# Kernel tuning notes

Hardware: AMD Instinct MI355X
Metric: run time of the kernel (lower is better)

## Reference

```python
import numpy as np
import jax
import jax.numpy as jnp
from jax import lax

D_MODEL = 1024
BATCH = 16
SEQ = 2048
DEPTH = 2

GRID_W = 64
CTX_LEN = 256

NA_HEADS = 8
NA_HEAD_DIM = 64
NA_WIDTH = NA_HEADS * NA_HEAD_DIM
NA_KH = 8
NA_KW = 16
NA_QB = 16
NA_BAND = 32
NA_NCB = GRID_W // NA_QB
LRU_WIDTH = 512
LRU_BLOCKS = 8
LRU_BLOCK = LRU_WIDTH // LRU_BLOCKS
LRU_CONV = 4
LRU_CONV_LEFT = 2
LRU_C = 8.0
SC_WIDTH = D_MODEL
SC_K = 3
D_FF = 2816
FFN_RES = 0.5
N_SUB = 3
N_MOD = 3 * N_SUB
ALPHA = (2.0 * DEPTH) ** 0.25
BETA = (8.0 * DEPTH) ** -0.25
LN_EPS = 1e-5
NEG_INF = -1e30

N_EVEN = (DEPTH + 1) // 2
N_ODD = DEPTH // 2
MIX0_IN = 3 * NA_WIDTH + 2 * LRU_WIDTH
MIX0_OUT = NA_WIDTH + LRU_WIDTH


def layer_norm(h, g, b):
    hf = h.astype(jnp.float32)
    mu = jnp.mean(hf, axis=-1, keepdims=True)
    var = jnp.mean(jnp.square(hf - mu), axis=-1, keepdims=True)
    return ((hf - mu) * lax.rsqrt(var + LN_EPS)).astype(h.dtype) * g + b


def modulate(h, m, k):
    return h * (1 + m[..., 3 * k + 1, :]) + m[..., 3 * k, :]


def post_norm_residual(h, y, m, k, g, b, res_w):
    return layer_norm(ALPHA * h + res_w * m[..., 3 * k + 2, :] * y, g, b)


def swiglu(h, w1, w3, w2):
    return (jax.nn.silu(h @ w1) * (h @ w3)) @ w2


def depthwise_conv(h, w, left):
    k, ch = w.shape
    return lax.conv_general_dilated(
        h, w[:, None, :].astype(h.dtype), (1,), [(left, k - 1 - left)],
        dimension_numbers=('NWC', 'WIO', 'NWC'), feature_group_count=ch)


def _na_column_tables():
    j = np.arange(NA_NCB)[:, None, None]
    u = np.arange(NA_QB)[None, :, None]
    v = np.arange(NA_BAND)[None, None, :]
    band = np.clip(NA_QB * np.arange(NA_NCB) - NA_KW // 2, 0, GRID_W - NA_BAND)
    q_col = NA_QB * j + u
    k_col = band[:, None, None] + v
    start = np.clip(q_col - NA_KW // 2, 0, GRID_W - NA_KW)
    mask = (k_col >= start) & (k_col < start + NA_KW)
    col_idx = np.clip(k_col - q_col + NA_KW - 1, 0, 2 * NA_KW - 2)
    return [int(s) for s in band], mask, col_idx


def neighbourhood_attention(q, k, v, k_ctx, v_ctx, rpb):
    bsz, n, nh, hd = q.shape
    rows = n // GRID_W
    kh = min(NA_KH, rows)
    nk = kh * NA_BAND
    bands, col_mask, col_idx = _na_column_tables()
    mask = np.broadcast_to(col_mask[:, :, None, :], (NA_NCB, NA_QB, kh, NA_BAND)).reshape(NA_NCB, NA_QB, nk)
    scale = hd ** -0.5
    qg = q.reshape(bsz, rows, NA_NCB, NA_QB, nh, hd)
    kg = k.reshape(bsz, rows, GRID_W, nh, hd)
    vg = v.reshape(bsz, rows, GRID_W, nh, hd)
    rpb_f = rpb.astype(jnp.float32)

    def gather_bands(t_rows):
        t = jnp.stack([t_rows[:, :, s:s + NA_BAND] for s in bands], axis=1)
        return t.reshape(bsz, NA_NCB, nk, nh, hd)

    def row_block(r):
        r0 = jnp.clip(r - kh // 2, 0, rows - kh)
        kb = gather_bands(lax.dynamic_slice_in_dim(kg, r0, kh, axis=1))
        vb = gather_bands(lax.dynamic_slice_in_dim(vg, r0, kh, axis=1))
        qr = lax.dynamic_index_in_dim(qg, r, axis=1, keepdims=False)
        s_loc = jnp.einsum('bjqhd,bjkhd->bhjqk', qr, kb, preferred_element_type=jnp.float32) * scale
        s_ctx = jnp.einsum('bjqhd,bchd->bhjqc', qr, k_ctx, preferred_element_type=jnp.float32) * scale
        row_off = r0 + jnp.arange(kh) - r + NA_KH - 1
        bias = rpb_f[:, row_off][:, :, col_idx]
        bias = bias.transpose(0, 2, 3, 1, 4).reshape(nh, NA_NCB, NA_QB, nk)
        s_loc = jnp.where(mask, s_loc + bias, NEG_INF)
        p = jax.nn.softmax(jnp.concatenate([s_loc, s_ctx], axis=-1), axis=-1).astype(v.dtype)
        return (jnp.einsum('bhjqk,bjkhd->bjqhd', p[..., :nk], vb)
                + jnp.einsum('bhjqc,bchd->bjqhd', p[..., nk:], v_ctx))

    out = lax.map(row_block, jnp.arange(rows))
    return jnp.moveaxis(out, 0, 1).reshape(bsz, n, nh * hd)


def context_attention(q, k, v):
    bsz, n, nh, hd = q.shape
    s = jnp.einsum('bqhd,bkhd->bhqk', q, k, preferred_element_type=jnp.float32) * hd ** -0.5
    p = jax.nn.softmax(s, axis=-1).astype(v.dtype)
    return jnp.einsum('bhqk,bkhd->bqhd', p, v).reshape(bsz, n, nh * hd)


def rglru_coeffs(xc, w_a, b_a, w_x, b_x, lam):
    bsz, n, rw = xc.shape
    xb = xc.reshape(bsz, n, LRU_BLOCKS, LRU_BLOCK)
    gate_r = jax.nn.sigmoid((jnp.einsum('bsnk,nkj->bsnj', xb, w_a).reshape(bsz, n, rw) + b_a).astype(jnp.float32))
    gate_i = jax.nn.sigmoid((jnp.einsum('bsnk,nkj->bsnj', xb, w_x).reshape(bsz, n, rw) + b_x).astype(jnp.float32))
    log_a = LRU_C * gate_r * jax.nn.log_sigmoid(lam.astype(jnp.float32))
    a = jnp.exp(log_a)
    b = jnp.sqrt(-jnp.expm1(2.0 * log_a)) * (gate_i * xc.astype(jnp.float32))
    return a, b


def linear_scan(a, b, h0):
    def combine(left, right):
        return left[0] * right[0], right[0] * left[1] + right[1]
    a_cum, h = lax.associative_scan(combine, (a, b), axis=1)
    return h + a_cum * h0[:, None, :]


def rglru_bidirectional(xc, w_a, b_a, w_x, b_x, lam, h0_fwd, h0_bwd):
    a_f, b_f = rglru_coeffs(xc, w_a[0], b_a[0], w_x[0], b_x[0], lam[0])
    a_b, b_b = rglru_coeffs(xc, w_a[1], b_a[1], w_x[1], b_x[1], lam[1])
    h_f = linear_scan(a_f, b_f, h0_fwd)
    h_b = linear_scan(a_b[:, ::-1], b_b[:, ::-1], h0_bwd)[:, ::-1]
    return (h_f + h_b).astype(xc.dtype), h_f[:, -1], h_b[:, 0]


def even_mixer(z, z_ctx, w_in, rpb, conv_w, conv_b, w_a, b_a, w_x, b_x, lam, w_out, with_ctx_out):
    cuts = [NA_WIDTH, 2 * NA_WIDTH, 3 * NA_WIDTH, 3 * NA_WIDTH + LRU_WIDTH]

    def project(t):
        bsz, n, _ = t.shape
        q, k, v, xr, gr = jnp.split(t @ w_in, cuts, axis=-1)
        hs = (bsz, n, NA_HEADS, NA_HEAD_DIM)
        xr = depthwise_conv(xr, conv_w, LRU_CONV_LEFT) + conv_b
        return q.reshape(hs), k.reshape(hs), v.reshape(hs), xr, gr

    qc, kc, vc, xc, gc = project(z_ctx)
    q, k, v, xl, gl = project(z)
    zeros = jnp.zeros((z.shape[0], LRU_WIDTH), jnp.float32)
    y_c, hf_ctx, hb_ctx = rglru_bidirectional(xc, w_a, b_a, w_x, b_x, lam, zeros, zeros)
    y_l, _, _ = rglru_bidirectional(xl, w_a, b_a, w_x, b_x, lam, hf_ctx, hb_ctx)
    na = neighbourhood_attention(q, k, v, kc, vc, rpb)
    out = jnp.concatenate([na, y_l * jax.nn.gelu(gl)], axis=-1) @ w_out
    out_ctx = None
    if with_ctx_out:
        ca = context_attention(qc, kc, vc)
        out_ctx = jnp.concatenate([ca, y_c * jax.nn.gelu(gc)], axis=-1) @ w_out
    return out, out_ctx


def short_conv_mixer(z, w_in, conv_w, w_out):
    gate_b, gate_c, xv = jnp.split(z @ w_in, 3, axis=-1)
    return (gate_b * depthwise_conv(gate_c * xv, conv_w, 1)) @ w_out


def setup_inputs(seed: int = 0) -> dict:
    key = jax.random.key(seed)
    ks = jax.random.split(key, 24)
    f32 = jnp.float32
    D = D_MODEL

    def nrm(k, shape, s):
        return jax.random.normal(k, shape, f32) * s

    u = jax.random.uniform(ks[19], (N_EVEN, 2, LRU_WIDTH), f32, 0.9, 0.999)
    s = u ** (1.0 / LRU_C)
    return {
        'x': nrm(ks[0], (BATCH, SEQ, D), 1.0),
        'c': nrm(ks[1], (BATCH, D), 1.0),
        'ctx': nrm(ks[2], (BATCH, CTX_LEN, D), 1.0),
        'c_ctx': nrm(ks[3], (D,), 1.0),
        'mod_w': nrm(ks[4], (DEPTH, D, N_MOD * D), 0.5 * D ** -0.5),
        'mod_b': nrm(ks[5], (DEPTH, N_MOD * D), 0.02),
        'ln_g': 1.0 + nrm(ks[6], (DEPTH, N_SUB, D), 0.02),
        'ln_b': nrm(ks[7], (DEPTH, N_SUB, D), 0.02),
        'ffn_w1': nrm(ks[8], (DEPTH, 2, D, D_FF), D ** -0.5),
        'ffn_w3': nrm(ks[9], (DEPTH, 2, D, D_FF), D ** -0.5),
        'ffn_w2': nrm(ks[10], (DEPTH, 2, D_FF, D), BETA * D_FF ** -0.5),
        'mix0_w_in': nrm(ks[11], (N_EVEN, D, MIX0_IN), D ** -0.5),
        'na_rpb': nrm(ks[12], (N_EVEN, NA_HEADS, 2 * NA_KH - 1, 2 * NA_KW - 1), 0.1),
        'lru_conv_w': nrm(ks[13], (N_EVEN, LRU_CONV, LRU_WIDTH), LRU_CONV ** -0.5),
        'lru_conv_b': nrm(ks[14], (N_EVEN, LRU_WIDTH), 0.02),
        'lru_w_a': nrm(ks[15], (N_EVEN, 2, LRU_BLOCKS, LRU_BLOCK, LRU_BLOCK), LRU_BLOCK ** -0.5),
        'lru_b_a': nrm(ks[16], (N_EVEN, 2, LRU_WIDTH), 0.02),
        'lru_w_x': nrm(ks[17], (N_EVEN, 2, LRU_BLOCKS, LRU_BLOCK, LRU_BLOCK), LRU_BLOCK ** -0.5),
        'lru_b_x': nrm(ks[18], (N_EVEN, 2, LRU_WIDTH), 0.02),
        'lru_lambda': jnp.log(s) - jnp.log1p(-s),
        'mix0_w_out': nrm(ks[20], (N_EVEN, MIX0_OUT, D), BETA * MIX0_OUT ** -0.5),
        'mix1_w_in': nrm(ks[21], (N_ODD, D, 3 * SC_WIDTH), D ** -0.5),
        'sconv_w': nrm(ks[22], (N_ODD, SC_K, SC_WIDTH), SC_K ** -0.5),
        'mix1_w_out': nrm(ks[23], (N_ODD, SC_WIDTH, D), BETA * SC_WIDTH ** -0.5),
    }


def reference(x, c, ctx, c_ctx, mod_w, mod_b, ln_g, ln_b, ffn_w1, ffn_w3, ffn_w2,
              mix0_w_in, na_rpb, lru_conv_w, lru_conv_b, lru_w_a, lru_b_a, lru_w_x, lru_b_x,
              lru_lambda, mix0_w_out, mix1_w_in, sconv_w, mix1_w_out):
    h = x
    hc = ctx
    cond = jax.nn.silu(c)
    cond_ctx = jax.nn.silu(c_ctx)
    for layer in range(DEPTH):
        even = layer % 2 == 0
        ctx_next = layer < DEPTH - 1
        ctx_here = ctx_next or even
        m = (cond @ mod_w[layer] + mod_b[layer]).reshape(-1, 1, N_MOD, D_MODEL)
        mc = (cond_ctx @ mod_w[layer] + mod_b[layer]).reshape(N_MOD, D_MODEL)
# ... rest of the reference not shown
```

## Files before the change

kernel.hip:

```cpp
#include <hip/hip_runtime.h>
#include <hip/hip_cooperative_groups.h>
#include <cstdio>
#include <cstdint>
namespace cg = cooperative_groups;
namespace pg8 {
#define PG8_LAS __attribute__((address_space(3)))
typedef unsigned short bf16_t;
typedef short bf16x8 __attribute__((ext_vector_type(8)));
typedef float f32x4 __attribute__((ext_vector_type(4)));
typedef unsigned u32x4 __attribute__((ext_vector_type(4)));
constexpr int BM = 256, BK = 64, HALF = 128, HTB = HALF * BK * 2  , STAGE_BYTES = 8 * HTB, NXCD = 8, WGM = 8;

__host__ __device__ __forceinline__ int lds_byte(int r, int c) { const int st = (r >> 4) * 2 + (c >> 5), rr = r & 15, cc = c & 31, ob = rr * 64 + cc * 2; return st * 1024 + (ob ^ (((ob >> 9) & 1) << 5)); }
__host__ __device__ __forceinline__ void stage_rc(int b, int& R, int& C) { const int st = b / 1024, sb = b % 1024, swz = sb ^ (((sb >> 9) & 1) << 5); R = (st >> 1) * 16 + swz / 64; C = (st & 1) * 32 + (swz % 64) / 2; }
__host__ __device__ __forceinline__ int perm32(int rho) { const int n = rho >> 4, i = rho & 15; return 8 * (i >> 2) + 4 * n + (i & 3); }

struct Unit { int pm, pn; };
struct Gemm { const bf16_t* A; const bf16_t* Bt; int M, N, K; };

struct StaticOrder {
    int nM, nN, nwg, G, c;
    __host__ __device__ void init(int M, int N, int G_, int c_) { nM = M / BM; nN = N / BM; nwg = nM * nN; G = G_; c = c_; }
    __host__ __device__ bool next(int i, Unit& u) const {
        const long L = (long)i * G + c; if (L >= nwg) return false;
// ... 125 lines not shown
            PG8_LDB(B1, 1, 1); PG8_STAGE(PG8_SB(1, 0), b3, voffB);
            PG8_BAR; PG8_WAIT_L(0); PG8_MMA(0, 1, At, B1); PG8_BAR;
            PG8_LDA(At, 1, 1); PG8_STAGE(PG8_SA(1, 0), a3, voffA);
            PG8_BAR; PG8_WAIT_L(0); PG8_MMA(1, 0, At, B0); PG8_BAR; PG8_SCHED;
            PG8_STAGE(PG8_SB(1, 1), b3 + hstep, voffB);
            PG8_WAIT_V(6); PG8_BAR; PG8_MMA(1, 1, At, B1); PG8_BAR;
            }
        }
        if constexpr (ALIGN_EPI) { if (wr == 0) PG8_BAR; }
        if constexpr (!Epi::AFTER_DRAIN) { E(acc, cur, wr, wc, fr, fq); S.done(cur); }
        if (!has_next) break;
#pragma unroll
        for (int a = 0; a < 2; ++a)
#pragma unroll
            for (int b = 0; b < 2; ++b)
#pragma unroll
                for (int m = 0; m < 4; ++m)
#pragma unroll
                    for (int n = 0; n < 2; ++n) acc[a][b][m][n] = (f32x4){0.f, 0.f, 0.f, 0.f};
        cur = nxt; cA = nA; cB = nB; ++ui;
        if constexpr (ALIGN_EPI) { if (wr == 1) PG8_BAR; }
    }
    PG8_WAIT_V(0);
    if constexpr (!ALIGN_EPI) { if (wr == 0) PG8_BAR; }
    PG8_BAR;
    if constexpr (Epi::AFTER_DRAIN) { E.fused(acc, cur, wr, wc, fr, fq, lds, wid, lane); S.done(cur); }
#undef PG8_SA
#undef PG8_SB
#undef PG8_STAGE
#undef PG8_LDA
#undef PG8_LDB
#undef PG8_MMA
#undef PG8_WAIT_V
#undef PG8_WAIT_L
#undef PG8_BAR
#undef PG8_SCHED
}
}

namespace pg8 {
__device__ __forceinline__ float silu_f(float x) { return x * __builtin_amdgcn_rcpf(1.0f + __expf(-x)); }
struct EpiSwiGLU {
    static constexpr bool PERM = true, AFTER_DRAIN = false;
    bf16_t* U; int ldc;
    __device__ __forceinline__ void operator()(const f32x4 (&acc)[2][2][4][2], const Unit& u, int wr, int wc, int fr, int fq) const {
        const int row0 = u.pm * BM + wr * 64 + fr; const int col0 = u.pn * HALF + wc * 32 + 8 * fq;
#pragma unroll
        for (int ai = 0; ai < 2; ++ai)
#pragma unroll
            for (int m = 0; m < 4; ++m) {
                bf16_t* rowp = U + (size_t)(row0 + ai * HALF + m * 16) * ldc + col0;
                const f32x4 a0 = acc[ai][0][m][0], a1 = acc[ai][0][m][1], g0 = acc[ai][1][m][0], g1 = acc[ai][1][m][1];
                u32x4 w;
                w.x = cvt_pk_bf16(silu_f(a0[0]) * g0[0], silu_f(a0[1]) * g0[1]); w.y = cvt_pk_bf16(silu_f(a0[2]) * g0[2], silu_f(a0[3]) * g0[3]);
                w.z = cvt_pk_bf16(silu_f(a1[0]) * g1[0], silu_f(a1[1]) * g1[1]); w.w = cvt_pk_bf16(silu_f(a1[2]) * g1[2], silu_f(a1[3]) * g1[3]);
                *(u32x4*)rowp = w;
            }
    }
};
struct EpiResid {
    static constexpr bool PERM = true, AFTER_DRAIN = false;
    const float* hin_lat; const float* hin_ctx; float* out_lat; float* out_ctx; const float* gate; float coef; float alpha;
    __device__ __forceinline__ void operator()(const f32x4 (&acc)[2][2][4][2], const Unit& u, int wr, int wc, int fr, int fq) const {
        const bool lat = u.pm < 128;
        const int rbase = (lat ? u.pm : u.pm - 128) * BM + wr * 64 + fr;
        const float* hin = lat ? hin_lat : hin_ctx; float* out = lat ? out_lat : out_ctx;
        const float* gv = gate + (size_t)(lat ? (u.pm >> 3) : 16) * 9216;
        const int col0 = u.pn * BM + wc * 32 + 8 * fq;
        f32x4 g4[2][2];
#pragma unroll
        for (int bj = 0; bj < 2; ++bj)
#pragma unroll
            for (int n = 0; n < 2; ++n) g4[bj][n] = *(const f32x4*)(gv + col0 + bj * HALF + 4 * n) * coef;
#pragma unroll
        for (int ai = 0; ai < 2; ++ai)
#pragma unroll
            for (int m = 0; m < 4; ++m) {
                const size_t off = (size_t)(rbase + ai * HALF + m * 16) * 1024 + col0;
#pragma unroll
                for (int bj = 0; bj < 2; ++bj)
#pragma unroll
                    for (int n = 0; n < 2; ++n) {
                        const f32x4 h4 = *(const f32x4*)(hin + off + bj * HALF + 4 * n);
                        *(f32x4*)(out + off + bj * HALF + 4 * n) = h4 * alpha + g4[bj][n] * acc[ai][bj][m][n];
                    }
            }
    }
};
struct EpiAny {
    static constexpr bool PERM = true, AFTER_DRAIN = false;
    int kind; EpiSwiGLU sw; EpiResid rs;
    __device__ __forceinline__ void operator()(const f32x4 (&acc)[2][2][4][2], const Unit& u, int wr, int wc, int fr, int fq) const {
        if (kind == 0) sw(acc, u, wr, wc, fr, fq);
        else if (kind == 1) rs(acc, u, wr, wc, fr, fq);
        else {
            const int row0 = u.pm * BM + wr * 64 + fr; const int col0 = u.pn * BM + wc * 32 + 8 * fq;
#pragma unroll
            for (int ai = 0; ai < 2; ++ai)
#pragma unroll
                for (int m = 0; m < 4; ++m) {
                    bf16_t* rowp = sw.U + (size_t)(row0 + ai * HALF + m * 16) * sw.ldc + col0;
#pragma unroll
                    for (int bj = 0; bj < 2; ++bj) {
                        const f32x4 v0 = acc[ai][bj][m][0], v1 = acc[ai][bj][m][1];
                        u32x4 w; w.x = cvt_pk_bf16(v0[0], v0[1]); w.y = cvt_pk_bf16(v0[2], v0[3]); w.z = cvt_pk_bf16(v1[0], v1[1]); w.w = cvt_pk_bf16(v1[2], v1[3]);
                        *(u32x4*)(rowp + bj * HALF) = w;
                    }
                }
        }
    }
};
}

#define LAS __attribute__((address_space(3)))
typedef unsigned short bf16;
typedef unsigned v4u __attribute__((ext_vector_type(4)));
typedef unsigned v2u __attribute__((ext_vector_type(2)));
typedef float f32x4 __attribute__((ext_vector_type(4)));
typedef short bf16x8 __attribute__((ext_vector_type(8)));
typedef short s16x4 __attribute__((ext_vector_type(4)));

constexpr int D = 1024, NB = 16, SEQ = 2048, CTXL = 256, DFF = 2816;
constexpr int ML = NB * SEQ, MC = NB * CTXL, MT = ML + MC;
constexpr int MODW = 9 * D;
constexpr int PW0 = 2560, PW1 = 3072;
constexpr float ALPHA = 1.4142135623730951f;
constexpr float LN_EPS = 1e-5f;
constexpr int LDS_BYTES = 147456;
constexpr size_t MiB = 1u << 20;
constexpr size_t WS_MODV = 1 * MiB, WS_HC = 4 * MiB, WS_W13 = 20 * MiB, WS_W2T = 64 * MiB, WS_WIN0 = 86 * MiB, WS_WOUT0 = 91 * MiB, WS_WIN1 = 93 * MiB, WS_WOUT1 = 99 * MiB;
constexpr size_t WS_A = 104 * MiB, WS_U = 176 * MiB, WS_HF = 376 * MiB, WS_END = 440 * MiB;
constexpr size_t W13_BYTES = 11 * MiB, W2T_BYTES = (size_t)1024 * 2816 * 2;

enum { PH_PROLOGUE = 0, PH_LN = 1, PH_UP = 2, PH_RES = 3, PH_BF16 = 4, PH_MIX0 = 5, PH_SCONV = 6 };
struct Phase { int type, M, N, K; const void* a; const void* b; void* o0; void* o1; const void* p0; const void* p1; const void* p2; const void* p3; float f0; int i0; };
struct Args { const float* in[24]; float* out; unsigned char* ws; Phase ph[24]; int nph; int pad; };

__device__ __forceinline__ unsigned f2bf(float f) { unsigned u = __builtin_bit_cast(unsigned, f); return (u + 0x7fffu + ((u >> 16) & 1u)) >> 16; }
__device__ __forceinline__ unsigned pk2(float lo, float hi) { return f2bf(lo) | (f2bf(hi) << 16); }
__device__ __forceinline__ float bf2f(unsigned short b) { return __builtin_bit_cast(float, (unsigned)b << 16); }
__device__ __forceinline__ float bflo(unsigned w) { return __builtin_bit_cast(float, w << 16); }
__device__ __forceinline__ float bfhi(unsigned w) { return __builtin_bit_cast(float, w & 0xffff0000u); }
__device__ __forceinline__ float wave_sum(float v) {
#pragma unroll
    for (int o = 1; o < 64; o <<= 1) v += __shfl_xor(v, o);
    return v;
}
__device__ __forceinline__ float sigmoid_f(float x) { return __builtin_amdgcn_rcpf(1.0f + __expf(-x)); }
__device__ __forceinline__ float gelu_tanh(float x) {
    const float u = 0.7978845608028654f * (x + 0.044715f * x * x * x);
    return x * sigmoid_f(2.0f * u);
}

__device__ __forceinline__ void transpose_item(const float* W, int N, bf16* WT, int K, int k0, int n0, int drow0, LAS float* scr, int lane) {
#pragma unroll 8
    for (int i = 0; i < 32; ++i) { const int kk = 2 * i + (lane >> 5); scr[kk * 33 + (lane & 31)] = W[(size_t)(k0 + kk) * N + n0 + (lane & 31)]; }
    asm volatile("s_waitcnt lgkmcnt(0)" ::: "memory");
    const int c = lane & 7;
#pragma unroll
    for (int j = 0; j < 4; ++j) { const int n = (lane >> 3) + 8 * j; const LAS float* s = scr + (8 * c) * 33 + n;
        v4u o; o.x = pk2(s[0 * 33], s[1 * 33]); o.y = pk2(s[2 * 33], s[3 * 33]); o.z = pk2(s[4 * 33], s[5 * 33]); o.w = pk2(s[6 * 33], s[7 * 33]);
        *(v4u*)(WT + (size_t)(drow0 + n) * K + k0 + 8 * c) = o; }
    asm volatile("s_waitcnt lgkmcnt(0)" ::: "memory");
}

__device__ __forceinline__ void prologue_phase(const Args& args, LAS unsigned char* lds, int bid, int G, int tid, int wave, int lane) {
    const float* c = args.in[1]; const float* c_ctx = args.in[3]; const float* mod_w = args.in[4]; const float* mod_b = args.in[5];
    float* MODV = (float*)(args.ws + WS_MODV);
    LAS float* COND = (LAS float*)lds;
    LAS float* RED = (LAS float*)(lds + 17 * 1024 * 4);
    if (bid < 288) {
        for (int idx = tid; idx < 17 * 1024; idx += 512) { const int b = idx >> 10, k = idx & 1023; const float v = b < 16 ? c[b * 1024 + k] : c_ctx[k]; COND[idx] = v * sigmoid_f(v); }
        __syncthreads();
        for (int it = bid; it < 288; it += G) {
            const int l = it / 144, j0 = (it % 144) * 64;
            float acc[17];
#pragma unroll
            for (int b = 0; b < 17; ++b) acc[b] = 0.f;
            const float* wp = mod_w + (size_t)l * 1024 * MODW + j0 + lane;
            for (int k = 128 * wave; k < 128 * wave + 128; k += 4) {
                const float w0 = wp[(size_t)k * MODW], w1 = wp[(size_t)(k + 1) * MODW], w2 = wp[(size_t)(k + 2) * MODW], w3 = wp[(size_t)(k + 3) * MODW];
#pragma unroll
                for (int b = 0; b < 17; ++b) { const f32x4 c4 = *(const LAS f32x4*)(COND + b * 1024 + k); acc[b] += c4.x * w0 + c4.y * w1 + c4.z * w2 + c4.w * w3; }
            }
#pragma unroll
            for (int b = 0; b < 17; ++b) RED[(wave * 17 + b) * 64 + lane] = acc[b];
            __syncthreads();
            for (int idx = tid; idx < 17 * 64; idx += 512) { const int b = idx >> 6, jj = idx & 63; float s = mod_b[l * MODW + j0 + jj];
#pragma unroll
                for (int w = 0; w < 8; ++w) s += RED[(w * 17 + b) * 64 + jj];
                MODV[(size_t)(l * 17 + b) * MODW + j0 + jj] = s; }
            __syncthreads();
        }
    }
    __syncthreads();
    LAS float* scr = (LAS float*)(lds + wave * 16384);
    const int gw = bid * 8 + wave, NGW = G * 8;
    for (int it = gw; it < 20736; it += NGW) {
        const float* W; bf16* WT; int N, K, r, interleave = 0, ioff = 0;
        if (it < 16896) {
            const int mi = it / 1408; r = it % 1408;
            if (mi < 8) { const int i = mi & 3; W = (mi < 4 ? args.in[8] : args.in[9]) + (size_t)i * 1024 * 2816; WT = (bf16*)(args.ws + WS_W13 + i * W13_BYTES); N = 2816; K = 1024; interleave = 1; ioff = mi < 4 ? 0 : 128; }
            else { const int i = mi - 8; W = args.in[10] + (size_t)i * 2816 * 1024; WT = (bf16*)(args.ws + WS_W2T + i * W2T_BYTES); N = 1024; K = 2816; }
        } else {
            r = it - 16896;
            if (r < 1280) { W = args.in[11]; WT = (bf16*)(args.ws + WS_WIN0); N = 2560; K = 1024; }
            else if (r < 1792) { r -= 1280; W = args.in[20]; WT = (bf16*)(args.ws + WS_WOUT0); N = 1024; K = 1024; }
            else if (r < 3328) { r -= 1792; W = args.in[21]; WT = (bf16*)(args.ws + WS_WIN1); N = 3072; K = 1024; }
            else { r -= 3328; W = args.in[23]; WT = (bf16*)(args.ws + WS_WOUT1); N = 1024; K = 1024; }
        }
        const int nblk = N / 32, kb = r / nblk, nb = r % nblk, n0 = 32 * nb;
        const int drow0 = interleave ? ((n0 >> 7) * 256 + (n0 & 127) + ioff) : n0;
        transpose_item(W, N, WT, K, 64 * kb, n0, drow0, scr, lane);
    }
}

__device__ __forceinline__ void ln_phase(const Phase& p, int bid, int G, int wave, int lane) {
    const float* zl = (const float*)p.a; const float* zc = (const float*)p.b; float* hl = (float*)p.o0; float* hc = (float*)p.o1;
    const float* g = (const float*)p.p0; const float* bb = (const float*)p.p1; const float* modv = (const float*)p.p2; bf16* A = (bf16*)p.p3;
    for (int row = bid * 8 + wave; row < p.M; row += G * 8) {
        const bool lat = row < ML;
        const float* src = lat ? zl + (size_t)row * D : zc + (size_t)(row - ML) * D;
        f32x4 v[4];
#pragma unroll
        for (int j = 0; j < 4; ++j) v[j] = ((const f32x4*)src)[lane + 64 * j];
        if (g) {
            float s = 0.f;
#pragma unroll
            for (int j = 0; j < 4; ++j) s += (v[j].x + v[j].y) + (v[j].z + v[j].w);
            const float mean = wave_sum(s) * (1.f / D); float s2 = 0.f;
#pragma unroll
            for (int j = 0; j < 4; ++j) { v[j] = v[j] - mean; s2 += (v[j].x * v[j].x + v[j].y * v[j].y) + (v[j].z * v[j].z + v[j].w * v[j].w); }
            const float rstd = 1.0f / sqrtf(wave_sum(s2) * (1.f / D) + LN_EPS);
            float* dst = lat ? hl + (size_t)row * D : hc + (size_t)(row - ML) * D;
#pragma unroll
            for (int j = 0; j < 4; ++j) { const f32x4 g4 = ((const f32x4*)g)[lane + 64 * j], b4 = ((const f32x4*)bb)[lane + 64 * j]; v[j] = v[j] * rstd * g4 + b4; ((f32x4*)dst)[lane + 64 * j] = v[j]; }
        }
        if (A) {
            const float* mrow = modv + (size_t)(lat ? (row >> 11) : 16) * MODW;
            v2u* ao = (v2u*)(A + (size_t)row * D);
#pragma unroll
            for (int j = 0; j < 4; ++j) { const f32x4 sh = ((const f32x4*)mrow)[lane + 64 * j], sc = ((const f32x4*)(mrow + D))[lane + 64 * j];
                const f32x4 a = v[j] * (sc + 1.0f) + sh; v2u w; w.x = pk2(a.x, a.y); w.y = pk2(a.z, a.w); ao[lane + 64 * j] = w; }
        }
    }
}

__device__ __forceinline__ void scan_phase(const Args& args, const Phase& p, LAS unsigned char* lds, int bid, int G, int tid, int wave, int lane) {
    const bf16* P = (const bf16*)p.a; bf16* OUT = (bf16*)p.o0; float* HF = (float*)p.o1;
    const float* conv_w = args.in[13]; const float* conv_b = args.in[14]; const float* w_a = args.in[15]; const float* b_a = args.in[16];
    const float* w_x = args.in[17]; const float* b_x = args.in[18]; const float* lam = args.in[19];
    LAS bf16* XB = (LAS bf16*)lds;
    LAS float* XF = (LAS float*)(lds + 18432);
    LAS float* AS = (LAS float*)(lds + 34816);
    LAS float* BS = (LAS float*)(lds + 51200);
    LAS float* AGG = (LAS float*)(lds + 67584);
    LAS float* CARRY = (LAS float*)(lds + 71680);
    const int fr = lane & 15, fq = lane >> 4;
    for (int u = bid; u < 256; u += G) {
        const int b = u >> 4, n = (u >> 1) & 7, half = u & 1;
        const int chb = n * 64 + half * 32;
        for (int dir = 0; dir < 2; ++dir) {
            bf16x8 Wg[2][2][2];
            float bia[2], bix[2], ls8[2];
#pragma unroll
            for (int ct = 0; ct < 2; ++ct) {
                const int chl = half * 32 + 16 * ct + fr;
#pragma unroll
                for (int gt = 0; gt < 2; ++gt) {
                    const float* wsrc = (gt == 0 ? w_a : w_x) + ((size_t)(dir * 8 + n) * 64) * 64 + chl;
#pragma unroll
                    for (int ks = 0; ks < 2; ++ks) {
                        const int k0 = 32 * ks + 8 * fq; v4u w;
                        w.x = pk2(wsrc[(k0 + 0) * 64], wsrc[(k0 + 1) * 64]); w.y = pk2(wsrc[(k0 + 2) * 64], wsrc[(k0 + 3) * 64]);
                        w.z = pk2(wsrc[(k0 + 4) * 64], wsrc[(k0 + 5) * 64]); w.w = pk2(wsrc[(k0 + 6) * 64], wsrc[(k0 + 7) * 64]);
                        Wg[ct][gt][ks] = __builtin_bit_cast(bf16x8, w);
                    }
                }
                bia[ct] = b_a[dir * 512 + n * 64 + chl]; bix[ct] = b_x[dir * 512 + n * 64 + chl];
                const float lm = lam[dir * 512 + n * 64 + chl];
                ls8[ct] = -8.0f * (fmaxf(-lm, 0.f) + log1pf(__expf(-fabsf(lm))));
            }
            __syncthreads();
            if (tid < 32) CARRY[tid] = 0.f;
            for (int step = 0; step < 18; ++step) {
                const int chunk = dir == 0 ? step : (step < 2 ? 1 - step : 19 - step);
                const bool is_ctx = chunk < 2;
                const int s0 = chunk * 128;
                const int seq_lo = is_ctx ? 0 : 256, seq_hi = is_ctx ? 256 : 2304;
                const int row_of_s0 = is_ctx ? (ML + b * CTXL + s0) : (b * SEQ + s0 - 256);
                {
                    const int tt = tid >> 2, cgp = tid & 3, c0 = n * 64 + cgp * 16;
                    float acc[16];
#pragma unroll
                    for (int e = 0; e < 16; ++e) acc[e] = conv_b[c0 + e];
#pragma unroll
                    for (int k = 0; k < 4; ++k) {
                        const int s2 = s0 + tt + k - 2;
                        if (s2 >= seq_lo && s2 < seq_hi) {
                            const bf16* xp = P + (size_t)(row_of_s0 + tt + k - 2) * PW0 + 1536 + c0;
                            const v4u x0 = *(const v4u*)xp, x1 = *(const v4u*)(xp + 8);
                            const float* wk = conv_w + k * 512 + c0;
                            acc[0] += wk[0] * bflo(x0.x); acc[1] += wk[1] * bfhi(x0.x); acc[2] += wk[2] * bflo(x0.y); acc[3] += wk[3] * bfhi(x0.y);
                            acc[4] += wk[4] * bflo(x0.z); acc[5] += wk[5] * bfhi(x0.z); acc[6] += wk[6] * bflo(x0.w); acc[7] += wk[7] * bfhi(x0.w);
                            acc[8] += wk[8] * bflo(x1.x); acc[9] += wk[9] * bfhi(x1.x); acc[10] += wk[10] * bflo(x1.y); acc[11] += wk[11] * bfhi(x1.y);
                            acc[12] += wk[12] * bflo(x1.z); acc[13] += wk[13] * bfhi(x1.z); acc[14] += wk[14] * bflo(x1.w); acc[15] += wk[15] * bfhi(x1.w);
// ... 69 lines not shown
    const bf16* P = (const bf16*)p.a; bf16* OUT = (bf16*)p.o0; const float* rpb = args.in[12];
    LAS unsigned char* VL = lds;
    LAS unsigned char* VC = lds + 73728;
    LAS float* XCH = (LAS float*)(lds + 110592);
    LAS float* RPB = (LAS float*)(lds + 131072);
    const int fr = lane & 15, fq = lane >> 4, part = wave >> 2, j = wave & 3;
    const int upb = (4096 + G - 1) / G;
    const int u_begin = bid * upb, u_end = (u_begin + upb < 4096) ? u_begin + upb : 4096;
    int prev_bh = -1;
    for (int u = u_begin; u < u_end; ++u) {
        const int bh = u >> 5, r = u & 31, b = bh >> 3, h = bh & 7;
        const int r0 = r < 4 ? 0 : (r > 28 ? 24 : r - 4);
        __syncthreads();
        {
            const bf16* vsrc = P + (size_t)(b * SEQ + r0 * 64) * PW0 + 1024 + h * 64;
            for (int cidx = tid; cidx < 4096; cidx += 512) { const int key = cidx >> 3, chk = cidx & 7; *(LAS v4u*)(VL + key * 144 + chk * 16) = *(const v4u*)(vsrc + (size_t)key * PW0 + chk * 8); }
            if (bh != prev_bh) {
                const bf16* csrc = P + (size_t)(ML + b * CTXL) * PW0 + 1024 + h * 64;
                for (int cidx = tid; cidx < 2048; cidx += 512) { const int key = cidx >> 3, chk = cidx & 7; *(LAS v4u*)(VC + key * 144 + chk * 16) = *(const v4u*)(csrc + (size_t)key * PW0 + chk * 8); }
                for (int i = tid; i < 465; i += 512) RPB[i] = rpb[h * 465 + i];
                prev_bh = bh;
            }
        }
        __syncthreads();
        const int band = j == 0 ? 0 : (j == 3 ? 32 : 16 * j - 8);
        const size_t qtok = (size_t)(b * SEQ + r * 64 + 16 * j + fr);
        const bf16* qp = P + qtok * PW0 + h * 64 + 8 * fq;
        const bf16x8 Q0 = *(const bf16x8*)qp, Q1 = *(const bf16x8*)(qp + 32);
        f32x4 S[16];
#pragma unroll
        for (int kt = 0; kt < 16; ++kt) {
            const size_t krow = part == 0 ? (size_t)(b * SEQ + (r0 + (kt >> 1)) * 64 + band + 16 * (kt & 1) + fr) : (size_t)(ML + b * CTXL + 16 * kt + fr);
            const bf16* kp = P + krow * PW0 + 512 + h * 64 + 8 * fq;
            const bf16x8 K0 = *(const bf16x8*)kp, K1 = *(const bf16x8*)(kp + 32);
            f32x4 s = (f32x4){0.f, 0.f, 0.f, 0.f};
            s = __builtin_amdgcn_mfma_f32_16x16x32_bf16(K0, Q0, s, 0, 0, 0);
            s = __builtin_amdgcn_mfma_f32_16x16x32_bf16(K1, Q1, s, 0, 0, 0);
            S[kt] = s;
        }
        float mx = -1e30f;
        if (part == 0) {
            const int qc = 16 * j + fr; const int start = qc < 8 ? 0 : (qc > 56 ? 48 : qc - 8);
#pragma unroll
            for (int kt = 0; kt < 16; ++kt) {
                const int roff = (r0 + (kt >> 1)) - r + 7;
#pragma unroll
                for (int v = 0; v < 4; ++v) {
                    const int kc = band + 16 * (kt & 1) + 4 * fq + v;
                    const bool valid = (kc >= start) && (kc < start + 16);
                    int ci = kc - qc + 15; ci = ci < 0 ? 0 : (ci > 30 ? 30 : ci);
                    const float bias = RPB[roff * 31 + ci];
                    const float sv = valid ? S[kt][v] * 0.125f + bias : -1e30f;
                    S[kt][v] = sv; mx = fmaxf(mx, sv);
                }
            }
        } else {
#pragma unroll
            for (int kt = 0; kt < 16; ++kt)
#pragma unroll
                for (int v = 0; v < 4; ++v) { const float sv = S[kt][v] * 0.125f; S[kt][v] = sv; mx = fmaxf(mx, sv); }
        }
        mx = fmaxf(mx, __shfl_xor(mx, 16)); mx = fmaxf(mx, __shfl_xor(mx, 32));
        float lsum = 0.f;
#pragma unroll
        for (int kt = 0; kt < 16; ++kt)
#pragma unroll
            for (int v = 0; v < 4; ++v) { const float pv = __expf(S[kt][v] - mx); S[kt][v] = pv; lsum += pv; }
        lsum += __shfl_xor(lsum, 16); lsum += __shfl_xor(lsum, 32);
        f32x4 O[4];
#pragma unroll
        for (int dt = 0; dt < 4; ++dt) O[dt] = (f32x4){0.f, 0.f, 0.f, 0.f};
        const LAS unsigned char* vb = part == 0 ? VL : VC;
#pragma unroll
        for (int i = 0; i < 8; ++i) {
            v4u pw; pw.x = pk2(S[2 * i][0], S[2 * i][1]); pw.y = pk2(S[2 * i][2], S[2 * i][3]); pw.z = pk2(S[2 * i + 1][0], S[2 * i + 1][1]); pw.w = pk2(S[2 * i + 1][2], S[2 * i + 1][3]);
            const bf16x8 Pb = __builtin_bit_cast(bf16x8, pw);
            const int rowb = (part == 0 ? i * 64 + band : 32 * i) + 4 * fq + (fr >> 2);
            const LAS unsigned char* va = vb + rowb * 144 + (fr & 3) * 8;
#pragma unroll
            for (int dt = 0; dt < 4; ++dt) {
                const s16x4 lo = __builtin_amdgcn_ds_read_tr16_b64_v4i16((LAS s16x4*)(va + dt * 32));
                const s16x4 hi = __builtin_amdgcn_ds_read_tr16_b64_v4i16((LAS s16x4*)(va + dt * 32 + 16 * 144));
                const bf16x8 Vop = (bf16x8){lo.x, lo.y, lo.z, lo.w, hi.x, hi.y, hi.z, hi.w};
                O[dt] = __builtin_amdgcn_mfma_f32_16x16x32_bf16(Vop, Pb, O[dt], 0, 0, 0);
            }
        }
        LAS float* xs = XCH + (j * 64 + lane) * 20;
        if (part == 1) {
#pragma unroll
            for (int dt = 0; dt < 4; ++dt) *(LAS f32x4*)(xs + 4 * dt) = O[dt];
            xs[16] = mx; xs[17] = lsum;
        }
        __syncthreads();
        if (part == 0) {
            const float m2 = xs[16], l2 = xs[17];
            const float mm = fmaxf(mx, m2), f1 = __expf(mx - mm), f2 = __expf(m2 - mm);
            const float inv = 1.0f / (lsum * f1 + l2 * f2);
            bf16* op = OUT + qtok * D + h * 64 + 4 * fq;
#pragma unroll
            for (int dt = 0; dt < 4; ++dt) {
                const f32x4 o2 = *(const LAS f32x4*)(xs + 4 * dt);
                const f32x4 o = (O[dt] * f1 + o2 * f2) * inv;
                v2u w; w.x = pk2(o.x, o.y); w.y = pk2(o.z, o.w);
                *(v2u*)(op + 16 * dt) = w;
            }
        }
    }
    __syncthreads();
}

__device__ __forceinline__ void sconv_load_u(const bf16* rp, float (&uu)[8]) {
    const v4u gc = *(const v4u*)(rp + 1024), xv = *(const v4u*)(rp + 2048);
    uu[0] = bflo(gc.x) * bflo(xv.x); uu[1] = bfhi(gc.x) * bfhi(xv.x); uu[2] = bflo(gc.y) * bflo(xv.y); uu[3] = bfhi(gc.y) * bfhi(xv.y);
    uu[4] = bflo(gc.z) * bflo(xv.z); uu[5] = bfhi(gc.z) * bfhi(xv.z); uu[6] = bflo(gc.w) * bflo(xv.w); uu[7] = bfhi(gc.w) * bfhi(xv.w);
}
__device__ __forceinline__ void sconv_phase(const Phase& p, int bid, int G, int tid) {
    const bf16* P = (const bf16*)p.a; const float* cw = (const float*)p.b; bf16* OUT = (bf16*)p.o0;
    for (int it = bid * 512 + tid; it < 2048 * 128; it += G * 512) {
        const int cgi = it & 127, run = it >> 7, c0 = cgi * 8, t0 = run * 16;
        float w0[8], w1[8], w2[8];
#pragma unroll
        for (int e = 0; e < 8; ++e) { w0[e] = cw[c0 + e]; w1[e] = cw[1024 + c0 + e]; w2[e] = cw[2048 + c0 + e]; }
        float up[8], uc[8], un[8];
        if ((t0 & 2047) == 0) {
#pragma unroll
            for (int e = 0; e < 8; ++e) up[e] = 0.f;
        } else sconv_load_u(P + (size_t)(t0 - 1) * PW1 + c0, up);
        sconv_load_u(P + (size_t)t0 * PW1 + c0, uc);
#pragma unroll 4
        for (int i = 0; i < 16; ++i) {
            const int t = t0 + i;
            if (((t + 1) & 2047) == 0) {
#pragma unroll
                for (int e = 0; e < 8; ++e) un[e] = 0.f;
            } else sconv_load_u(P + (size_t)(t + 1) * PW1 + c0, un);
            const v4u gb = *(const v4u*)(P + (size_t)t * PW1 + c0);
            float y[8];
#pragma unroll
            for (int e = 0; e < 8; ++e) y[e] = w0[e] * up[e] + w1[e] * uc[e] + w2[e] * un[e];
            v4u o;
            o.x = pk2(bflo(gb.x) * y[0], bfhi(gb.x) * y[1]); o.y = pk2(bflo(gb.y) * y[2], bfhi(gb.y) * y[3]);
            o.z = pk2(bflo(gb.z) * y[4], bfhi(gb.z) * y[5]); o.w = pk2(bflo(gb.w) * y[6], bfhi(gb.w) * y[7]);
            *(v4u*)(OUT + (size_t)t * D + c0) = o;
#pragma unroll
            for (int e = 0; e < 8; ++e) { up[e] = uc[e]; uc[e] = un[e]; }
        }
    }
}

__global__ void __launch_bounds__(512, 2) fwd_megakernel(Args args) {
    extern __shared__ __attribute__((aligned(16))) unsigned char lds_raw[];
    cg::grid_group grid = cg::this_grid();
    LAS unsigned char* lds = (LAS unsigned char*)lds_raw;
    for (int pi = 0; pi < args.nph; ++pi) {
        const Phase& p = args.ph[pi];
        const int type = p.type;
        int tid = threadIdx.x, bid = blockIdx.x, G = gridDim.x;
        asm volatile("" : "+v"(tid)); asm volatile("" : "+s"(bid)); asm volatile("" : "+s"(G));
        const int lane = tid & 63, wave = __builtin_amdgcn_readfirstlane(tid >> 6);
        if (type == PH_PROLOGUE) {
            prologue_phase(args, lds, bid, G, tid, wave, lane);
        } else if (type == PH_LN) {
            ln_phase(p, bid, G, wave, lane);
        } else if (type == PH_UP || type == PH_RES || type == PH_BF16) {
            pg8::Gemm g{(const pg8::bf16_t*)p.a, (const pg8::bf16_t*)p.b, p.M, p.N, p.K}; pg8::StaticOrder S; S.init(p.M, p.N, G, bid);
            pg8::EpiAny E;
            E.kind = type == PH_UP ? 0 : (type == PH_RES ? 1 : 2);
            E.sw.U = (pg8::bf16_t*)p.o0; E.sw.ldc = type == PH_UP ? DFF : p.N;
            E.rs.hin_lat = (const float*)p.p0; E.rs.hin_ctx = (const float*)p.p1; E.rs.out_lat = (float*)p.o0; E.rs.out_ctx = (float*)p.o1; E.rs.gate = (const float*)p.p2; E.rs.coef = p.f0; E.rs.alpha = ALPHA;
            pg8::gemm_phase<pg8::EpiAny, pg8::StaticOrder, true, true>(lds, g, S, E, tid);
        } else if (type == PH_MIX0) {
            scan_phase(args, p, lds, bid, G, tid, wave, lane);
            attn_phase(args, p, lds, bid, G, tid, wave, lane);
        } else if (type == PH_SCONV) {
            sconv_phase(p, bid, G, tid);
        }
        grid.sync();
    }
}

extern "C" void kernel_launch(void* const* d_in, const int* in_sizes, int n_in, void* d_out, int out_size, void* d_ws, size_t ws_size, hipStream_t stream) {
    static int grid = 0;
    if (grid == 0) {
        if (n_in != 24 || out_size != ML * D || ws_size < WS_END) { fprintf(stderr, "kernel_launch: unexpected shapes (n_in %d out %d ws %zu)\n", n_in, out_size, ws_size); grid = -1; return; }
        int dev = 0, cus = 0, per_cu = 0;
        if (hipGetDevice(&dev) != hipSuccess || hipDeviceGetAttribute(&cus, hipDeviceAttributeMultiprocessorCount, dev) != hipSuccess) { grid = -1; return; }
        if (hipFuncSetAttribute((const void*)fwd_megakernel, hipFuncAttributeMaxDynamicSharedMemorySize, LDS_BYTES) != hipSuccess) { fprintf(stderr, "kernel_launch: hipFuncSetAttribute failed\n"); grid = -1; return; }
        if (hipOccupancyMaxActiveBlocksPerMultiprocessor(&per_cu, (const void*)fwd_megakernel, 512, LDS_BYTES) != hipSuccess || per_cu < 1) { fprintf(stderr, "kernel_launch: occupancy query gave %d\n", per_cu); per_cu = 1; }
        (void)hipGetLastError();
        grid = cus * per_cu;
    }
    if (grid < 0) return;
    Args a{};
    for (int i = 0; i < 24; ++i) a.in[i] = (const float*)d_in[i];
    a.out = (float*)d_out; a.ws = (unsigned char*)d_ws;
    unsigned char* ws = (unsigned char*)d_ws;
    float* MODV = (float*)(ws + WS_MODV); float* HC = (float*)(ws + WS_HC);
    bf16* Abuf = (bf16*)(ws + WS_A); bf16* Ubuf = (bf16*)(ws + WS_U); float* HF = (float*)(ws + WS_HF);
    const float* x = a.in[0]; const float* ctx = a.in[2]; const float* ln_g = a.in[6]; const float* ln_b = a.in[7];
    float* out = (float*)d_out;
    int n = 0;
    auto add = [&](Phase p) { a.ph[n++] = p; };
    auto mk = [&]() { Phase p{}; return p; };
    auto W13 = [&](int i) { return (const void*)(ws + WS_W13 + i * W13_BYTES); };
    auto W2T = [&](int i) { return (const void*)(ws + WS_W2T + i * W2T_BYTES); };
    auto modv = [&](int l, int slot) { return (const void*)(MODV + (size_t)l * 17 * MODW + (size_t)slot * D); };
    auto ph_ln = [&](int M, const float* zl, const float* zc, float* hl, float* hc, const float* g, const float* b, const void* mv, void* A) {
        Phase p = mk(); p.type = PH_LN; p.M = M; p.a = zl; p.b = zc; p.o0 = hl; p.o1 = hc; p.p0 = g; p.p1 = b; p.p2 = mv; p.p3 = A; add(p); };
    auto ph_up = [&](int M, int wi) { Phase p = mk(); p.type = PH_UP; p.M = M; p.N = 2 * DFF; p.K = D; p.a = Abuf; p.b = W13(wi); p.o0 = Ubuf; add(p); };
    auto ph_res = [&](int M, int K, const void* A, const void* Bt, const float* hl, const float* hc, float* ol, float* oc, const void* gate, float coef) {
        Phase p = mk(); p.type = PH_RES; p.M = M; p.N = D; p.K = K; p.a = A; p.b = Bt; p.p0 = hl; p.p1 = hc; p.o0 = ol; p.o1 = oc; p.p2 = gate; p.f0 = coef; add(p); };
    auto ph_bf16 = [&](int M, int N, const void* Bt) { Phase p = mk(); p.type = PH_BF16; p.M = M; p.N = N; p.K = D; p.a = Abuf; p.b = Bt; p.o0 = Ubuf; add(p); };
    { Phase p = mk(); p.type = PH_PROLOGUE; add(p); }
    ph_ln(MT, x, ctx, nullptr, nullptr, nullptr, nullptr, modv(0, 0), Abuf);
    ph_up(MT, 0);
    ph_res(MT, DFF, Ubuf, W2T(0), x, ctx, out, HC, modv(0, 2), 0.5f);
    ph_ln(MT, out, HC, out, HC, ln_g + 0 * D, ln_b + 0 * D, modv(0, 3), Abuf);
    ph_bf16(MT, PW0, ws + WS_WIN0);
    { Phase p = mk(); p.type = PH_MIX0; p.a = Ubuf; p.o0 = Abuf; p.o1 = HF; add(p); }
    ph_res(ML, D, Abuf, ws + WS_WOUT0, out, HC, out, HC, modv(0, 5), 1.0f);
    ph_ln(ML, out, HC, out, HC, ln_g + 1 * D, ln_b + 1 * D, modv(0, 6), Abuf);
    ph_up(ML, 1);
    ph_res(ML, DFF, Ubuf, W2T(1), out, HC, out, HC, modv(0, 8), 0.5f);
    ph_ln(ML, out, HC, out, HC, ln_g + 2 * D, ln_b + 2 * D, modv(1, 0), Abuf);
    ph_up(ML, 2);
    ph_res(ML, DFF, Ubuf, W2T(2), out, HC, out, HC, modv(1, 2), 0.5f);
    ph_ln(ML, out, HC, out, HC, ln_g + 3 * D, ln_b + 3 * D, modv(1, 3), Abuf);
    ph_bf16(ML, PW1, ws + WS_WIN1);
    { Phase p = mk(); p.type = PH_SCONV; p.a = Ubuf; p.b = a.in[22]; p.o0 = Abuf; add(p); }
    ph_res(ML, D, Abuf, ws + WS_WOUT1, out, HC, out, HC, modv(1, 5), 1.0f);
    ph_ln(ML, out, HC, out, HC, ln_g + 4 * D, ln_b + 4 * D, modv(1, 6), Abuf);
    ph_up(ML, 3);
    ph_res(ML, DFF, Ubuf, W2T(3), out, HC, out, HC, modv(1, 8), 0.5f);
    ph_ln(ML, out, HC, out, HC, ln_g + 5 * D, ln_b + 5 * D, nullptr, nullptr);
    a.nph = n;
    void* kargs[] = {&a};
    hipError_t e = hipLaunchCooperativeKernel((const void*)fwd_megakernel, dim3(grid), dim3(512), kargs, LDS_BYTES, stream);
    if (e != hipSuccess) fprintf(stderr, "kernel_launch: cooperative launch failed: %s (grid %d)\n", hipGetErrorString(e), grid);
}
```

Before: 4.531 ms.

## Replace grid-wide cooperative sync with hierarchical per-XCD atomic barrier

Swaps the cooperative-groups grid.sync between megakernel phases for a two-level barrier. Blocks first arrive on a counter local to their XCD. The last arriver of each XCD then joins a top-level counter, and each XCD gets released by its own generation word. The aim is to cut cross-XCD atomic traffic and latency on the roughly 20 inter-phase barriers. The cost is a per-launch memset of workspace for the counters, plus the risk of correctness or deadlock issues (mitigated by a spin timeout) and possible overlap with other workspace data.

```diff
diff --git a/kernel.hip b/kernel.hip
--- a/kernel.hip
+++ b/kernel.hip
@@ -301,6 +301,76 @@
     return x * sigmoid_f(2.0f * u);
 }
 
+typedef __attribute__((address_space(1))) unsigned gu32;
+#define RLX_AGENT __ATOMIC_RELAXED, __HIP_MEMORY_SCOPE_AGENT
+#define XB_TMO      128
+#define XB_XCNT(j)  (256  + 64 * (j))
+#define XB_XSUB(j)  (1280 + 64 * (j))
+#define XB_XGEN(j)  (2304 + 64 * (j))
+#define XB_TOP      3328
+#define XB_TOPGEN   3392
+#define XCD_BAR_WORDS 3456
+#define XB_SPIN_CAP (1u << 18)
+
+__device__ __forceinline__ unsigned xb_ld(unsigned* p)              { return __hip_atomic_load(p, __ATOMIC_RELAXED, __HIP_MEMORY_SCOPE_AGENT); }
+__device__ __forceinline__ unsigned xb_add(unsigned* p, unsigned v) { return __hip_atomic_fetch_add(p, v, __ATOMIC_RELAXED, __HIP_MEMORY_SCOPE_AGENT); }
+__device__ __forceinline__ unsigned xb_xcc_id() { return (unsigned)__builtin_amdgcn_s_getreg((3 << 11) | 20) & 0xFu; }
+#define XB_SPIN(cond, bar) do { unsigned _sp = 0; while (cond) { __builtin_amdgcn_s_sleep(1); \
+    if ((++_sp & 255u) == 0u) { if (xb_ld(&(bar)[XB_TMO])) break; if (_sp > XB_SPIN_CAP) { atomicAdd(&(bar)[XB_TMO], 1u); break; } } } } while (0)
+
+struct XcdBarrier {
+    unsigned* bar; unsigned x;
+    volatile LAS unsigned* st;
+};
+
+__device__ __forceinline__ XcdBarrier xcd_barrier_post(unsigned* bar, volatile LAS unsigned* st) {
+    XcdBarrier b; b.bar = bar; b.x = xb_xcc_id(); b.st = st;
+    if (threadIdx.x == 0) (void)xb_add(&bar[XB_XCNT(b.x)], 1u);
+    return b;
+}
+__device__ __forceinline__ void xcd_barrier_complete(unsigned* bar, unsigned x, unsigned& nloc, unsigned& nx) {
+    const unsigned G = gridDim.x * gridDim.y * gridDim.z;
+    unsigned sum, cnt, mine, sp = 0u;
+    for (;;) {
+        sum = 0u; cnt = 0u; mine = 0u;
+#pragma unroll
+        for (unsigned j = 0; j < 16; ++j) { const unsigned c = xb_ld(&bar[XB_XCNT(j)]); sum += c; cnt += (c > 0u) ? 1u : 0u; mine = (j == x) ? c : mine; }
+        if (sum == G) break;
+        __builtin_amdgcn_s_sleep(1);
+        if ((++sp & 255u) == 0u) { if (xb_ld(&bar[XB_TMO])) break; if (sp > XB_SPIN_CAP) { atomicAdd(&bar[XB_TMO], 1u); break; } }
+    }
+    nloc = mine > 0u ? mine : 1u; nx = cnt > 0u ? cnt : 1u;
+}
+
+__device__ __forceinline__ void xcd_barrier(const XcdBarrier& b) {
+    asm volatile("s_waitcnt vmcnt(0)" ::: "memory");
+    __syncthreads();
+    if (threadIdx.x == 0) {
+        unsigned* bar = b.bar;
+        __builtin_amdgcn_s_waitcnt(0);
+        unsigned nloc = b.st[0], nx = b.st[1];
+        if (nloc == 0u) { xcd_barrier_complete(bar, b.x, nloc, nx); b.st[0] = nloc; b.st[1] = nx; }
+        const unsigned old = xb_add(&bar[XB_XSUB(b.x)], 1u);
+        const unsigned gen = old / nloc;
+        if (old + 1u == (gen + 1u) * nloc) {
+            __builtin_amdgcn_fence(__ATOMIC_RELEASE, "agent");
+            asm volatile("s_waitcnt vmcnt(0)" ::: "memory");
+            const unsigned og = xb_add(&bar[XB_TOP], 1u);
+            const unsigned tg = og / nx;
+            if (og + 1u == (tg + 1u) * nx) xb_add(&bar[XB_TOPGEN], 1u);
+            else XB_SPIN(xb_ld(&bar[XB_TOPGEN]) == tg, bar);
+            __builtin_amdgcn_fence(__ATOMIC_ACQUIRE, "agent");
+            xb_add(&bar[XB_XGEN(b.x)], 1u);
+            asm volatile("s_waitcnt vmcnt(0)" ::: "memory");
+        } else {
+            XB_SPIN(xb_ld(&bar[XB_XGEN(b.x)]) == gen, bar);
+            __builtin_amdgcn_fence(__ATOMIC_ACQUIRE, "agent");
+            asm volatile("s_waitcnt vmcnt(0)" ::: "memory");
+        }
+    }
+    __syncthreads();
+}
+
 __device__ __forceinline__ void transpose_item(const float* W, int N, bf16* WT, int K, int k0, int n0, int drow0, LAS float* scr, int lane) {
 #pragma unroll 8
     for (int i = 0; i < 32; ++i) { const int kk = 2 * i + (lane >> 5); scr[kk * 33 + (lane & 31)] = W[(size_t)(k0 + kk) * N + n0 + (lane & 31)]; }
@@ -676,6 +746,10 @@
     extern __shared__ __attribute__((aligned(16))) unsigned char lds_raw[];
     cg::grid_group grid = cg::this_grid();
     LAS unsigned char* lds = (LAS unsigned char*)lds_raw;
+    volatile LAS unsigned* bst = (volatile LAS unsigned*)(lds + LDS_BYTES - 64);
+    if (threadIdx.x < 16) bst[threadIdx.x] = 0u;
+    __syncthreads();
+    const XcdBarrier xbar = xcd_barrier_post((unsigned*)args.ws, bst);
     for (int pi = 0; pi < args.nph; ++pi) {
         const Phase& p = args.ph[pi];
         const int type = p.type;
@@ -699,7 +773,7 @@
         } else if (type == PH_SCONV) {
             sconv_phase(p, bid, G, tid);
         }
-        grid.sync();
+        if (pi == 0) grid.sync(); else xcd_barrier(xbar);
     }
 }
 
@@ -715,6 +789,7 @@
         grid = cus * per_cu;
     }
     if (grid < 0) return;
+    if (hipMemsetAsync(d_ws, 0, 65536, stream) != hipSuccess) { fprintf(stderr, "kernel_launch: memset failed\n"); return; }
     Args a{};
     for (int i = 0; i < 24; ++i) a.in[i] = (const float*)d_in[i];
     a.out = (float*)d_out; a.ws = (unsigned char*)d_ws;
```

Measured after the change: 4.083 ms. -9.9%, faster.
